# Optimization experiments

Measured on AMD Instinct MI355X. Metric: run time of the kernel, lower is better.

Reference implementation:

```python
import math
import jax, jax.numpy as jnp
from jax import lax

D_MODEL = 1024
BATCH = 2
SEQ = 8192
DEPTH = 4

N_MIXERS = 3
MIXER_ORDER = ('gla', 'diff', 'sgu')
EPS = 1e-6
NEG_INF = -1e30
D_FF = 4 * D_MODEL

GLA_HEADS = 4
GLA_DK = D_MODEL // 2
GLA_DV = D_MODEL
GLA_HK = GLA_DK // GLA_HEADS
GLA_HV = GLA_DV // GLA_HEADS
GLA_RANK = 16
GLA_GATE_NORM = 16.0
GLA_CHUNK = 64
GLA_IN = 2 * GLA_DK + 2 * GLA_DV

DIFF_HEAD_DIM = 64
DIFF_HEADS = D_MODEL // (2 * DIFF_HEAD_DIM)
DIFF_QBLOCK = 128
DIFF_IN = 4 * DIFF_HEADS * DIFF_HEAD_DIM + 2 * DIFF_HEADS * DIFF_HEAD_DIM

SGU_CHUNK = 128
SGU_WIDTH = D_MODEL
SGU_GROUPS = 8
SGU_GROUP_DIM = SGU_WIDTH // SGU_GROUPS


def rmsnorm(x, g):
    xf = x.astype(jnp.float32)
    y = xf * lax.rsqrt(jnp.mean(xf * xf, axis=-1, keepdims=True) + EPS)
    return (y * g.astype(jnp.float32)).astype(x.dtype)


def head_rms(o):
    return o * lax.rsqrt(jnp.mean(o * o, axis=-1, keepdims=True) + EPS)


def alibi_slopes(n_heads):
    return 2.0 ** (-8.0 * jnp.arange(1, n_heads + 1, dtype=jnp.float32) / n_heads)


def gla_mixer(h, w_in, gate_w1, gate_w2, gate_b, head_norm, w_out):
    B, T, _ = h.shape
    C = GLA_CHUNK
    nC = T // C
    f32 = jnp.float32
    proj = h @ w_in
    q, k, v, g = jnp.split(proj, [GLA_DK, 2 * GLA_DK, 2 * GLA_DK + GLA_DV], axis=-1)
    log_a = jax.nn.log_sigmoid(((h @ gate_w1) @ gate_w2 + gate_b).astype(f32)) / GLA_GATE_NORM

    def chunked(t, d):
        return t.reshape(B, nC, C, GLA_HEADS, d).transpose(0, 3, 1, 2, 4).astype(f32)

    q = chunked(q, GLA_HK) * (GLA_HK ** -0.5)
    k = chunked(k, GLA_HK)
    v = chunked(v, GLA_HV)
    b = jnp.cumsum(chunked(log_a, GLA_HK), axis=3)
    b_last = b[:, :, :, -1:, :]
    q_dec = q * jnp.exp(b)
    k_inv = k * jnp.exp(-b)
    k_to_end = k * jnp.exp(b_last - b)
    causal = jnp.tril(jnp.ones((C, C), dtype=bool))
    att = jnp.where(causal, jnp.einsum('bhncd,bhnsd->bhncs', q_dec, k_inv), 0.0)
    o_intra = jnp.einsum('bhncs,bhnsv->bhncv', att, v)
    kv = jnp.einsum('bhncd,bhncv->bhndv', k_to_end, v)
    decay = jnp.exp(b_last[:, :, :, 0, :])

    def step(S, inp):
        kv_n, dec_n = inp
        return dec_n[..., None] * S + kv_n, S

    S0 = jnp.zeros((B, GLA_HEADS, GLA_HK, GLA_HV), f32)
    _, S_prev = lax.scan(step, S0, (kv.transpose(2, 0, 1, 3, 4), decay.transpose(2, 0, 1, 3)))
    S_prev = S_prev.transpose(1, 2, 0, 3, 4)
    o = o_intra + jnp.einsum('bhncd,bhndv->bhncv', q_dec, S_prev)
    o = head_rms(o) * head_norm.astype(f32)
    o = o.transpose(0, 2, 3, 1, 4).reshape(B, T, GLA_DV)
    o = o * jax.nn.silu(g.astype(f32))
    return o.astype(h.dtype) @ w_out


def diff_mixer(h, w_in, lq1, lk1, lq2, lk2, head_norm, w_out, layer_idx):
    B, T, _ = h.shape
    H, Dh, QB = DIFF_HEADS, DIFF_HEAD_DIM, DIFF_QBLOCK
    nQ = T // QB
    f32 = jnp.float32
    lambda_init = 0.8 - 0.6 * math.exp(-0.3 * layer_idx)
    lam = (jnp.exp(jnp.sum(lq1.astype(f32) * lk1.astype(f32)))
           - jnp.exp(jnp.sum(lq2.astype(f32) * lk2.astype(f32))) + lambda_init)
    proj = h @ w_in
    q, k, v = jnp.split(proj, [2 * H * Dh, 4 * H * Dh], axis=-1)
    q = q.reshape(B, T, H, 2, Dh) * (Dh ** -0.5)
    k = k.reshape(B, T, H, 2, Dh)
    v = v.reshape(B, T, H, 2 * Dh)
    slopes = alibi_slopes(H)[:, None, None, None]
    pos_k = jnp.arange(T)
    q_blocks = jnp.moveaxis(q.reshape(B, nQ, QB, H, 2, Dh), 1, 0)

    def attend_block(args):
        q_blk, blk = args
        pos_q = blk * QB + jnp.arange(QB)
        dist = pos_q[:, None] - pos_k[None, :]
        s = jnp.einsum('bqhrd,bkhrd->bhrqk', q_blk, k).astype(f32)
        s = jnp.where(dist >= 0, s - slopes * dist.astype(f32), NEG_INF)
        p = jax.nn.softmax(s, axis=-1)
        p = p[:, :, 0] - lam * p[:, :, 1]
        return jnp.einsum('bhqk,bkhv->bqhv', p.astype(v.dtype), v)

    o = lax.map(attend_block, (q_blocks, jnp.arange(nQ)))
    o = jnp.moveaxis(o, 0, 1).reshape(B, T, H, 2 * Dh).astype(f32)
    o = head_rms(o) * head_norm.astype(f32) * (1.0 - lambda_init)
    return o.reshape(B, T, H * 2 * Dh).astype(h.dtype) @ w_out


def sgu_mixer(h, w_in, b_in, v_norm, w_s, b_s, w_out):
    B, T, _ = h.shape
    C = SGU_CHUNK
    nC = T // C
    uv = jax.nn.gelu(h @ w_in + b_in)
    u, v = jnp.split(uv, 2, axis=-1)
    v = rmsnorm(v, v_norm)
    vc = v.reshape(B, nC, C, SGU_GROUPS, SGU_GROUP_DIM)
    w = w_s * jnp.tril(jnp.ones((C, C), w_s.dtype))
    s = jnp.einsum('gts,bnsgd->bntgd', w, vc) + b_s.T[:, :, None]
    return (u * s.reshape(B, T, SGU_WIDTH)) @ w_out


def sq_relu_mlp(h, w1, w2):
    a = jax.nn.relu(h @ w1)
    return (a * a) @ w2


def setup_inputs(seed: int = 0) -> dict:
    key = jax.random.key(seed)
    keys = iter(jax.random.split(key, 64))

    def nrm(shape, scale):
        return scale * jax.random.normal(next(keys), shape, jnp.float32)

    def gain(n):
        return 1.0 + 0.05 * jax.random.normal(next(keys), (n,), jnp.float32)

    inp = {'x': jax.random.normal(next(keys), (BATCH, SEQ, D_MODEL), jnp.float32)}
    for i in range(DEPTH):
        p = 'l%d_' % i
        kind = MIXER_ORDER[i % N_MIXERS]
        inp[p + 'norm1'] = gain(D_MODEL)
        if kind == 'gla':
            inp[p + 'w_in'] = nrm((D_MODEL, GLA_IN), D_MODEL ** -0.5)
            inp[p + 'gate_w1'] = nrm((D_MODEL, GLA_RANK), D_MODEL ** -0.5)
            inp[p + 'gate_w2'] = nrm((GLA_RANK, GLA_DK), GLA_RANK ** -0.5)
            inp[p + 'gate_b'] = nrm((GLA_DK,), 0.1)
            inp[p + 'head_norm'] = gain(GLA_HV)
            inp[p + 'w_out'] = nrm((GLA_DV, D_MODEL), GLA_DV ** -0.5)
        elif kind == 'diff':
            inp[p + 'w_in'] = nrm((D_MODEL, DIFF_IN), D_MODEL ** -0.5)
            for nm in ('lambda_q1', 'lambda_k1', 'lambda_q2', 'lambda_k2'):
                inp[p + nm] = nrm((DIFF_HEAD_DIM,), 0.1)
            inp[p + 'head_norm'] = gain(2 * DIFF_HEAD_DIM)
            inp[p + 'w_out'] = nrm((2 * DIFF_HEADS * DIFF_HEAD_DIM, D_MODEL), D_MODEL ** -0.5)
        else:
            inp[p + 'w_in'] = nrm((D_MODEL, 2 * SGU_WIDTH), D_MODEL ** -0.5)
            inp[p + 'b_in'] = nrm((2 * SGU_WIDTH,), 0.02)
            inp[p + 'v_norm'] = gain(SGU_WIDTH)
            inp[p + 'w_s'] = nrm((SGU_GROUPS, SGU_CHUNK, SGU_CHUNK), 0.5 * SGU_CHUNK ** -0.5)
            inp[p + 'b_s'] = 1.0 + nrm((SGU_GROUPS, SGU_CHUNK), 0.05)
            inp[p + 'w_out'] = nrm((SGU_WIDTH, D_MODEL), SGU_WIDTH ** -0.5)
        inp[p + 'norm2'] = gain(D_MODEL)
        inp[p + 'mlp_w1'] = nrm((D_MODEL, D_FF), D_MODEL ** -0.5)
        inp[p + 'mlp_w2'] = nrm((D_FF, D_MODEL), D_FF ** -0.5)
    inp['final_norm'] = gain(D_MODEL)
    return inp


def reference(x,
              l0_norm1, l0_w_in, l0_gate_w1, l0_gate_w2, l0_gate_b, l0_head_norm, l0_w_out,
              l0_norm2, l0_mlp_w1, l0_mlp_w2,
              l1_norm1, l1_w_in, l1_lambda_q1, l1_lambda_k1, l1_lambda_q2, l1_lambda_k2,
              l1_head_norm, l1_w_out, l1_norm2, l1_mlp_w1, l1_mlp_w2,
              l2_norm1, l2_w_in, l2_b_in, l2_v_norm, l2_w_s, l2_b_s, l2_w_out,
              l2_norm2, l2_mlp_w1, l2_mlp_w2,
              l3_norm1, l3_w_in, l3_gate_w1, l3_gate_w2, l3_gate_b, l3_head_norm, l3_w_out,
              l3_norm2, l3_mlp_w1, l3_mlp_w2,
              final_norm):
    layers = (
        (l0_norm1, lambda h: gla_mixer(h, l0_w_in, l0_gate_w1, l0_gate_w2, l0_gate_b, l0_head_norm, l0_w_out),
         l0_norm2, l0_mlp_w1, l0_mlp_w2),
        (l1_norm1, lambda h: diff_mixer(h, l1_w_in, l1_lambda_q1, l1_lambda_k1, l1_lambda_q2, l1_lambda_k2,
                                        l1_head_norm, l1_w_out, 1),
         l1_norm2, l1_mlp_w1, l1_mlp_w2),
        (l2_norm1, lambda h: sgu_mixer(h, l2_w_in, l2_b_in, l2_v_norm, l2_w_s, l2_b_s, l2_w_out),
         l2_norm2, l2_mlp_w1, l2_mlp_w2),
        (l3_norm1, lambda h: gla_mixer(h, l3_w_in, l3_gate_w1, l3_gate_w2, l3_gate_b, l3_head_norm, l3_w_out),
         l3_norm2, l3_mlp_w1, l3_mlp_w2),
    )
    for i in range(DEPTH):
        norm1, mixer, norm2, w1, w2 = layers[i]
        x = x + mixer(rmsnorm(x, norm1))
        x = x + sq_relu_mlp(rmsnorm(x, norm2), w1, w2)
    return rmsnorm(x, final_norm)
```

## Files before the change

kernel.hip:

```cpp
#include <hip/hip_runtime.h>
#include <hip/hip_cooperative_groups.h>
#include <cstdio>
#include <cstdint>
namespace cg = cooperative_groups;

#ifndef MK_ONE_LAUNCH
#define MK_ONE_LAUNCH 1
#endif

#define GAS __attribute__((address_space(1)))
#define LAS __attribute__((address_space(3)))
typedef unsigned short bf16;
typedef unsigned v4u __attribute__((ext_vector_type(4)));
typedef unsigned v2u __attribute__((ext_vector_type(2)));
typedef float f32x4 __attribute__((ext_vector_type(4)));

constexpr int NB = 2, T = 8192, D = 1024, NTOK = NB * T, FF = 4096;
constexpr float EPS = 1e-6f;
constexpr float LOG2E = 1.4426950408889634f;
constexpr int NWAVES = 8, NTHR = 512;
constexpr int K_GLA = 0, K_DIFF = 1, K_SGU = 2;
constexpr int GLA_H = 4, GLA_HK = 128, GLA_HV = 256, GLA_C = 64, GLA_NC = T / GLA_C;
constexpr int GLA_PITCH = 3584;
constexpr int DIFF_H = 8, DIFF_PITCH = 3072;
// ... 1187 lines not shown
        w0.x = pk2(o[0] * rs * hn[0], o[1] * rs * hn[1]); w0.y = pk2(o[2] * rs * hn[2], o[3] * rs * hn[3]); w0.z = pk2(o[4] * rs * hn[4], o[5] * rs * hn[5]); w0.w = pk2(o[6] * rs * hn[6], o[7] * rs * hn[7]);
        w1.x = pk2(o[8] * rs * hn[8], o[9] * rs * hn[9]); w1.y = pk2(o[10] * rs * hn[10], o[11] * rs * hn[11]); w1.z = pk2(o[12] * rs * hn[12], o[13] * rs * hn[13]); w1.w = pk2(o[14] * rs * hn[14], o[15] * rs * hn[15]);
        bf16* op = proj + (size_t)row * DIFF_PITCH + h * 128 + sub * 16;
        *(v4u*)op = w0; *(v4u*)(op + 8) = w1;
    }
}

typedef short mbf16x8 __attribute__((ext_vector_type(8)));
typedef short ms16x4 __attribute__((ext_vector_type(4)));
typedef float mf32x16 __attribute__((ext_vector_type(16)));
#define MFMA32(a, b, c) __builtin_amdgcn_mfma_f32_32x32x16_bf16(a, b, c, 0, 0, 0)
__device__ __forceinline__ int crow32(int r, int hi) { return (r & 3) + 8 * (r >> 2) + 4 * hi; }
__device__ __forceinline__ mbf16x8 frag_rk(const LAS unsigned char* base, int stride, int row0, int k0, int lane) {
    return *(const LAS mbf16x8*)(base + (row0 + (lane & 31)) * stride + (k0 + 8 * (lane >> 5)) * 2);
}
__device__ __forceinline__ mbf16x8 frag_kn(const LAS unsigned char* base, int stride, int k0, int n0, int lane) {
    const int i = lane & 15, g = lane >> 4;
    const LAS unsigned char* p = base + (k0 + 8 * (g >> 1) + (i >> 2)) * stride + (n0 + 16 * (g & 1) + 4 * (i & 3)) * 2;
    const ms16x4 lo = __builtin_bit_cast(ms16x4, __builtin_amdgcn_ds_read_tr16_b64_v4i16((LAS ms16x4*)p));
    const ms16x4 hi = __builtin_bit_cast(ms16x4, __builtin_amdgcn_ds_read_tr16_b64_v4i16((LAS ms16x4*)(p + 4 * stride)));
    return (mbf16x8){lo[0], lo[1], lo[2], lo[3], hi[0], hi[1], hi[2], hi[3]};
}
__device__ __forceinline__ mf32x16 zero16() { mf32x16 z;
#pragma unroll
    for (int r = 0; r < 16; ++r) z[r] = 0.f; return z; }

__device__ __forceinline__ void phase_sgu_mfma(LAS unsigned char* lds, const Ctx& a, const LayerP& P, int vcu, int G, bool dummy = false) {
    const int tid = otid(), lane = tid & 63, wave = __builtin_amdgcn_readfirstlane(tid >> 6);
    bf16* proj = (bf16*)(a.ws + WS_H); const float* vssq = (const float*)(a.ws + WS_VSSQ);
    const float* v_norm = P.e1; const float* w_s = P.e2; const float* b_s = P.e3;
    constexpr int SA = 272, SV = 320, SO = 132;
    LAS unsigned char* WA = lds;
    LAS unsigned char* VV = lds + 128 * SA;
    LAS float* RS = (LAS float*)(lds + 128 * SA + 128 * SV);
    LAS float* OS = (LAS float*)lds;
    const int tm = wave & 3, nh = wave >> 2, hi = lane >> 5;
    for (int u = vcu; u < NB * (T / SGU_C) * SGU_G; u += G) {
        const int g = u % SGU_G, bc = u / SGU_G;
        const int row0 = bc * SGU_C;
        if (tid < 128) RS[tid] = row_rstd(vssq, row0 + tid);
#pragma unroll
        for (int i = 0; i < 4; ++i) { const int ch = tid + NTHR * i, r = ch >> 4, c16 = ch & 15;
            const v4u w = *(const v4u*)(proj + (size_t)(row0 + r) * SGU_PITCH + 1024 + g * 128 + c16 * 8);
            *(LAS v4u*)(VV + r * SV + c16 * 16) = w; }
        __syncthreads();
#pragma unroll
        for (int i = 0; i < 8; ++i) { const int idx = tid + NTHR * i, t = idx >> 5, s4 = (idx & 31) * 4;
            const f32x4 w = *(const f32x4*)(w_s + (size_t)g * 16384 + t * 128 + s4);
            const float x0 = (s4 + 0 <= t) ? w.x * RS[s4 + 0] : 0.f, x1 = (s4 + 1 <= t) ? w.y * RS[s4 + 1] : 0.f, x2 = (s4 + 2 <= t) ? w.z * RS[s4 + 2] : 0.f, x3 = (s4 + 3 <= t) ? w.w * RS[s4 + 3] : 0.f;
            v2u o; o.x = pk2(x0, x1); o.y = pk2(x2, x3); *(LAS v2u*)(WA + t * SA + s4 * 2) = o; }
        __syncthreads();
        mf32x16 acc0 = zero16(), acc1 = zero16();
        for (int ks = 0; ks < 2 * (tm + 1); ++ks) {
            const mbf16x8 af = frag_rk(WA, SA, 32 * tm, 16 * ks, lane);
            const mbf16x8 b0 = frag_kn(VV, SV, 16 * ks, 64 * nh, lane), b1 = frag_kn(VV, SV, 16 * ks, 64 * nh + 32, lane);
            acc0 = MFMA32(af, b0, acc0); acc1 = MFMA32(af, b1, acc1);
        }
        __syncthreads();
#pragma unroll
        for (int r = 0; r < 16; ++r) { const int row = 32 * tm + crow32(r, hi);
            OS[row * SO + 64 * nh + (lane & 31)] = acc0[r]; OS[row * SO + 64 * nh + 32 + (lane & 31)] = acc1[r]; }
        __syncthreads();
#pragma unroll
        for (int i = 0; i < 4; ++i) { const int ch = tid + NTHR * i, t = ch >> 4, c8 = (ch & 15) * 8;
            const f32x4 s0 = *(const LAS f32x4*)(OS + t * SO + c8), s1 = *(const LAS f32x4*)(OS + t * SO + c8 + 4);
            const f32x4 n0 = *(const f32x4*)(v_norm + g * 128 + c8), n1 = *(const f32x4*)(v_norm + g * 128 + c8 + 4);
            const float bs = b_s[g * 128 + t];
            bf16* up = proj + (size_t)(row0 + t) * SGU_PITCH + g * 128 + c8;
            const v4u uw = *(const v4u*)up;
            v4u o;
            o.x = pk2(bflo(uw.x) * (n0.x * s0.x + bs), bfhi(uw.x) * (n0.y * s0.y + bs)); o.y = pk2(bflo(uw.y) * (n0.z * s0.z + bs), bfhi(uw.y) * (n0.w * s0.w + bs));
            o.z = pk2(bflo(uw.z) * (n1.x * s1.x + bs), bfhi(uw.z) * (n1.y * s1.y + bs)); o.w = pk2(bflo(uw.w) * (n1.z * s1.z + bs), bfhi(uw.w) * (n1.w * s1.w + bs));
            if (dummy) *(v4u*)((bf16*)(a.ws + WS_XB) + (size_t)(row0 + t) * 1024 + g * 128 + c8) = o; else *(v4u*)up = o; }
        __syncthreads();
    }
}

__device__ __forceinline__ void phase_gla_kv_mfma(LAS unsigned char* lds, const Ctx& a, int vcu, int G) {
    const int tid = otid(), lane = tid & 63, wave = __builtin_amdgcn_readfirstlane(tid >> 6), hi = lane >> 5;
    const bf16* proj = (const bf16*)(a.ws + WS_H); bf16* state = (bf16*)(a.ws + WS_STATE); float* dec = (float*)(a.ws + WS_DEC);
    constexpr int SV = 576, SK = 320, SS = 272;
    LAS unsigned char* VV = lds;
    LAS unsigned char* KE = lds + 64 * SV;
    LAS unsigned char* ST = lds;
    LAS float* TOT = (LAS float*)(lds + 256 * SS);
    for (int u = vcu; u < NB * GLA_H * GLA_NC; u += G) {
        const int n = u % GLA_NC, bh = u / GLA_NC, h = bh % GLA_H, b = bh / GLA_H;
        const int row0 = b * T + n * GLA_C;
        GlaCum c; gla_cumsum(c, proj, row0, h, TOT, tid);
        const int cp = tid & 63, part = tid >> 6;
#pragma unroll
        for (int i = 0; i < 8; ++i) { const int t = 8 * part + i; const unsigned w = *(const unsigned*)(proj + (size_t)(row0 + t) * GLA_PITCH + 512 + h * 128 + 2 * cp);
            *(LAS unsigned*)(KE + t * SK + 4 * cp) = pk2(bflo(w) * __expf(c.tot0 - c.b0[i]), bfhi(w) * __expf(c.tot1 - c.b1[i])); }
        if (part == 0) { dec[(size_t)u * 128 + 2 * cp] = __expf(c.tot0); dec[(size_t)u * 128 + 2 * cp + 1] = __expf(c.tot1); }
#pragma unroll
        for (int i = 0; i < 4; ++i) { const int ch = tid + NTHR * i, r = ch >> 5, c16 = ch & 31;
            *(LAS v4u*)(VV + r * SV + c16 * 16) = *(const v4u*)(proj + (size_t)(row0 + r) * GLA_PITCH + 1024 + h * 256 + c16 * 8); }
        __syncthreads();
        mf32x16 acc[4];
#pragma unroll
        for (int nt = 0; nt < 4; ++nt) acc[nt] = zero16();
#pragma unroll
        for (int ks = 0; ks < 4; ++ks) { const mbf16x8 af = frag_kn(VV, SV, 16 * ks, 32 * wave, lane);
#pragma unroll
            for (int nt = 0; nt < 4; ++nt) { const mbf16x8 bfr = frag_kn(KE, SK, 16 * ks, 32 * nt, lane); acc[nt] = MFMA32(af, bfr, acc[nt]); } }
        __syncthreads();
#pragma unroll
        for (int nt = 0; nt < 4; ++nt)
#pragma unroll
            for (int r = 0; r < 16; ++r) *(LAS bf16*)(ST + (32 * wave + crow32(r, hi)) * SS + (32 * nt + (lane & 31)) * 2) = (bf16)f2bf(acc[nt][r]);
        __syncthreads();
#pragma unroll
        for (int i = 0; i < 8; ++i) { const int ch = tid + NTHR * i, vd = ch >> 4, c16 = ch & 15;
            *(v4u*)(state + ((size_t)u * 256 + vd) * 128 + c16 * 8) = *(const LAS v4u*)(ST + vd * SS + c16 * 16); }
        __syncthreads();
    }
}
__device__ __forceinline__ void phase_gla_out_mfma(LAS unsigned char* lds, const Ctx& a, const LayerP& P, int vcu, int G, bool dummy = false) {
    const int tid = otid(), lane = tid & 63, wave = __builtin_amdgcn_readfirstlane(tid >> 6), hi = lane >> 5;
    bf16* proj = (bf16*)(a.ws + WS_H); const bf16* state = (const bf16*)(a.ws + WS_STATE);
    const float* head_norm = P.e3;
    constexpr int SQ = 272, SA = 144, SV = 576, SO = 260;
    LAS unsigned char* QD = lds;
    LAS unsigned char* KI = lds + 64 * SQ;
    LAS unsigned char* AT = lds + 2 * 64 * SQ;
    LAS unsigned char* VV = lds + 2 * 64 * SQ + 64 * SA;
    LAS float* TOT = (LAS float*)(lds + 80896);
    LAS float* OS = (LAS float*)lds;
    for (int u = vcu; u < NB * GLA_H * GLA_NC; u += G) {
        const int n = u % GLA_NC, bh = u / GLA_NC, h = bh % GLA_H, b = bh / GLA_H;
        const int row0 = b * T + n * GLA_C;
        mbf16x8 sfr[8];
        { const bf16* sp = state + ((size_t)u * 256 + 32 * wave + (lane & 31)) * 128 + 8 * hi;
#pragma unroll
          for (int ks = 0; ks < 8; ++ks) sfr[ks] = *(const mbf16x8*)(sp + 16 * ks); }
        GlaCum c; gla_cumsum(c, proj, row0, h, TOT, tid);
        const int cp = tid & 63, part = tid >> 6;
#pragma unroll
        for (int i = 0; i < 8; ++i) { const int t = 8 * part + i;
            const unsigned wq = *(const unsigned*)(proj + (size_t)(row0 + t) * GLA_PITCH + h * 128 + 2 * cp);
            const unsigned wk = *(const unsigned*)(proj + (size_t)(row0 + t) * GLA_PITCH + 512 + h * 128 + 2 * cp);
            const float e0 = __expf(c.b0[i]), e1 = __expf(c.b1[i]);
            *(LAS unsigned*)(QD + t * SQ + 4 * cp) = pk2(bflo(wq) * 0.08838834764831845f * e0, bfhi(wq) * 0.08838834764831845f * e1);
            *(LAS unsigned*)(KI + t * SQ + 4 * cp) = pk2(bflo(wk) / e0, bfhi(wk) / e1); }
#pragma unroll
        for (int i = 0; i < 4; ++i) { const int ch = tid + NTHR * i, r = ch >> 5, c16 = ch & 31;
            *(LAS v4u*)(VV + r * SV + c16 * 16) = *(const v4u*)(proj + (size_t)(row0 + r) * GLA_PITCH + 1024 + h * 256 + c16 * 8); }
        __syncthreads();
        if (wave < 4) {
            const int mi = wave >> 1, ni = wave & 1;
            mf32x16 at = zero16();
            if (!(mi == 0 && ni == 1)) {
#pragma unroll
                for (int ks = 0; ks < 8; ++ks) at = MFMA32(frag_rk(QD, SQ, 32 * mi, 16 * ks, lane), frag_rk(KI, SQ, 32 * ni, 16 * ks, lane), at);
            }
#pragma unroll
            for (int r = 0; r < 16; ++r) { const int cc = 32 * mi + crow32(r, hi), ss = 32 * ni + (lane & 31);
                *(LAS bf16*)(AT + cc * SA + ss * 2) = (bf16)f2bf((ss <= cc) ? at[r] : 0.f); }
        }
        __syncthreads();
        mf32x16 acc[2]; acc[0] = zero16(); acc[1] = zero16();
#pragma unroll
        for (int ks = 0; ks < 4; ++ks) { const mbf16x8 bfr = frag_kn(VV, SV, 16 * ks, 32 * wave, lane);
            if (ks < 2) acc[0] = MFMA32(frag_rk(AT, SA, 0, 16 * ks, lane), bfr, acc[0]);
            acc[1] = MFMA32(frag_rk(AT, SA, 32, 16 * ks, lane), bfr, acc[1]); }
#pragma unroll
        for (int ks = 0; ks < 8; ++ks) { acc[0] = MFMA32(frag_rk(QD, SQ, 0, 16 * ks, lane), sfr[ks], acc[0]); acc[1] = MFMA32(frag_rk(QD, SQ, 32, 16 * ks, lane), sfr[ks], acc[1]); }
        __syncthreads();
#pragma unroll
        for (int mi = 0; mi < 2; ++mi)
#pragma unroll
            for (int r = 0; r < 16; ++r) OS[(32 * mi + crow32(r, hi)) * SO + 32 * wave + (lane & 31)] = acc[mi][r];
        __syncthreads();
#pragma unroll
        for (int p = 0; p < 4; ++p) { const int cc = p * 16 + wave * 2 + hi, c8 = (lane & 31) * 8;
            const f32x4 s0 = *(const LAS f32x4*)(OS + cc * SO + c8), s1 = *(const LAS f32x4*)(OS + cc * SO + c8 + 4);
            float ss = (s0.x * s0.x + s0.y * s0.y) + (s0.z * s0.z + s0.w * s0.w) + (s1.x * s1.x + s1.y * s1.y) + (s1.z * s1.z + s1.w * s1.w);
            ss += __shfl_xor(ss, 1); ss += __shfl_xor(ss, 2); ss += __shfl_xor(ss, 4); ss += __shfl_xor(ss, 8); ss += __shfl_xor(ss, 16);
            const float rs = __builtin_amdgcn_rsqf(ss * (1.0f / 256.0f) + EPS);
            const f32x4 n0 = *(const f32x4*)(head_norm + c8), n1 = *(const f32x4*)(head_norm + c8 + 4);
            const v4u gw = *(const v4u*)(proj + (size_t)(row0 + cc) * GLA_PITCH + 2048 + h * 256 + c8);
            const float gg[8] = {bflo(gw.x), bfhi(gw.x), bflo(gw.y), bfhi(gw.y), bflo(gw.z), bfhi(gw.z), bflo(gw.w), bfhi(gw.w)};
            const float ov[8] = {s0.x * n0.x, s0.y * n0.y, s0.z * n0.z, s0.w * n0.w, s1.x * n1.x, s1.y * n1.y, s1.z * n1.z, s1.w * n1.w};
            float o[8];
#pragma unroll
            for (int j = 0; j < 8; ++j) o[j] = ov[j] * rs * (gg[j] * __builtin_amdgcn_rcpf(1.f + __builtin_amdgcn_exp2f(-gg[j] * LOG2E)));
            v4u w; w.x = pk2(o[0], o[1]); w.y = pk2(o[2], o[3]); w.z = pk2(o[4], o[5]); w.w = pk2(o[6], o[7]);
            if (dummy) *(v4u*)((bf16*)(a.ws + WS_XB) + (size_t)(row0 + cc) * 1024 + h * 256 + c8) = w;
            else *(v4u*)(proj + (size_t)(row0 + cc) * GLA_PITCH + 1024 + h * 256 + c8) = w; }
        __syncthreads();
    }
}
#ifndef USE_MFMA_SGU
#define USE_MFMA_SGU 1
#endif
#ifndef USE_MFMA_GLA
#define USE_MFMA_GLA 1
#endif

constexpr int PH_PER_LAYER = 8, NPHASE = 4 * PH_PER_LAYER + 1;
__host__ __device__ inline bool phase_is_noop(int ph) {
    if (ph >= 4 * PH_PER_LAYER) return false;
    const int L = ph / PH_PER_LAYER, s = ph % PH_PER_LAYER;
    const bool gla = (L == 0 || L == 3), diff = (L == 1);
    return (s == 3 && !gla && !diff) || (s == 4 && !gla);
}

#ifndef PROBE_KIND
#define PROBE_KIND 0
#endif
#ifndef PROBE_REP
#define PROBE_REP 2
#endif
template <int L> __device__ __forceinline__ LayerP layer_params_ct(const CAS cfptr* in) {
    constexpr int base = (L == 0) ? 1 : (L == 1) ? 11 : (L == 2) ? 22 : 32;
    constexpr int kind = (L == 1) ? K_DIFF : (L == 2) ? K_SGU : K_GLA;
    constexpr int sh = (kind == K_DIFF) ? 1 : 0;
    LayerP p; p.kind = kind;
    p.norm1 = in[base]; p.w_in = in[base + 1];
    p.e0 = in[base + 2]; p.e1 = in[base + 3]; p.e2 = in[base + 4]; p.e3 = in[base + 5]; p.e4 = in[base + 6];
    p.w_out = in[base + 6 + sh]; p.norm2 = in[base + 7 + sh]; p.w1 = in[base + 8 + sh]; p.w2 = in[base + 9 + sh];
    p.nin = (kind == K_GLA) ? GLA_PITCH : (kind == K_DIFF) ? DIFF_PITCH : SGU_PITCH;
    p.mixoff = (kind == K_GLA) ? 1024 : 0;
    return p;
}
__device__ __forceinline__ void seam_xcd(const CAS Args* ap, LAS unsigned char* lds_k) {
#if PROBE_KIND == 1
    for (int br = 0; br < PROBE_REP; ++br)
#endif
    { XcdBarrier bb; bb.bar = (unsigned*)(ap->ws + WS_CTL) + 4096; bb.x = xb_xcc_id(); bb.st = (volatile LAS unsigned*)(lds_k + MISC_OFF) + 8; xcd_barrier(bb); }
}
#define PH_BEGIN(PK) { const int nrep_ = (PROBE_KIND == (PK) && (PK) != 0) ? PROBE_REP : 1; \
    for (int rep_ = 0; rep_ < nrep_; ++rep_) { \
    int vcu = vcu0, G = G0; asm volatile("" : "+s"(vcu), "+s"(G)); \
    LAS unsigned char* lds = lds_k; asm volatile("" : "+s"(lds)); \
    const CAS Args* ap = (const CAS Args*)__builtin_amdgcn_kernarg_segment_ptr(); asm volatile("" : "+s"(ap)); \
    Ctx args; args.in0 = ap->in[0]; args.in42 = ap->in[42]; args.out = ap->out; args.ws = ap->ws; \
    bf16* Wb = (bf16*)(args.ws + WS_W); bf16* XB = (bf16*)(args.ws + WS_XB); bf16* HB = (bf16*)(args.ws + WS_H); \
    float* SSQ = (float*)(args.ws + WS_SSQ); float* VSSQ = (float*)(args.ws + WS_VSSQ); \
    const LayerP P = layer_params_ct<L>((const CAS cfptr*)ap); \
    (void)Wb; (void)XB; (void)HB; (void)SSQ; (void)VSSQ; (void)P; (void)vcu; (void)G; (void)lds;
#define PH_END_SEAM   seam_xcd(ap, lds_k); } }
#define PH_END_NOSEAM } }

template <int L> __device__ __forceinline__ void run_layer(LAS unsigned char* lds_k, int vcu0, int G0) {
    constexpr int kind = (L == 1) ? K_DIFF : (L == 2) ? K_SGU : K_GLA;
    PH_BEGIN(5) phase_conv(lds, args, P, L, vcu, G);
    if (L == 0) { if (rep_ + 1 == nrep_) cg::this_grid().sync(); else seam_xcd(ap, lds_k); } else seam_xcd(ap, lds_k);
    PH_END_NOSEAM
    PH_BEGIN(3) { EpiIn E{kind, HB, SSQ, (kind == K_GLA) ? P.e2 : P.e0, VSSQ, (unsigned*)(args.ws + WS_CTL) + CW_QKMAX}; run_gemm(lds, XB, D, Wb + WOFF_IN, NTOK, P.nin, D, E, vcu, G); } PH_END_SEAM
    if constexpr (kind == K_GLA) {
        PH_BEGIN(4) phase_gla_kv_mfma(lds, args, vcu, G); PH_END_SEAM
        PH_BEGIN(0) phase_gla_scan(args, vcu, G); PH_END_SEAM
        PH_BEGIN(9) phase_gla_out_mfma(lds, args, P, vcu, G, rep_ + 1 < nrep_); PH_END_SEAM
    } else if constexpr (kind == K_DIFF) {
        PH_BEGIN(7)
            if (rep_ > 0) { if (blockIdx.x == 0 && otid() == 0) __hip_atomic_store((unsigned*)(ap->ws + WS_CTL) + CW_QUEUE, 0u, RLX_AGENT); seam_xcd(ap, lds_k); }
            phase_diff_mfma((char*)lds_raw, lds, args, vcu, G);
        PH_END_SEAM
        PH_BEGIN(6) phase_diff_combine(args, P, vcu, G); PH_END_SEAM
    } else {
        PH_BEGIN(10) phase_sgu_mfma(lds, args, P, vcu, G, rep_ + 1 < nrep_); PH_END_SEAM
    }
    PH_BEGIN(L == 0 ? 8 : 0) { EpiRes E{(L == 0) ? args.in0 : args.out, args.out, XB, SSQ}; run_gemm(lds, HB + P.mixoff, P.nin, Wb + WOFF_OUT, NTOK, D, D, E, vcu, G); } PH_END_SEAM
    PH_BEGIN(2) { EpiHid E{HB, SSQ}; run_gemm(lds, XB, D, Wb + WOFF_1, NTOK, FF, D, E, vcu, G); } PH_END_SEAM
    PH_BEGIN(0) { EpiRes E{args.out, args.out, XB, SSQ}; run_gemm(lds, HB, FF, Wb + WOFF_2, NTOK, D, FF, E, vcu, G); } PH_END_SEAM
}

__global__ void __launch_bounds__(NTHR, 2) trunk_fwd(Args kargs) {
    LAS unsigned char* const lds_k = (LAS unsigned char*)lds_raw;
    const int G0 = gridDim.x; const int bx = blockIdx.x;
    const int vcu0 = (G0 % 8 == 0) ? (bx % 8) * (G0 / 8) + bx / 8 : bx;
    { const int tid = threadIdx.x;
      for (int u = tid; u < (LDS_BYTES - LDSCTL_OFF) / 4; u += NTHR) ((LAS unsigned*)(lds_k + LDSCTL_OFF))[u] = 0u;
      __syncthreads();
      if ((tid & 63) == 0) ((LAS unsigned*)(lds_k + TIDTAB_OFF))[hw_slot()] = (unsigned)(tid >> 6);
      __syncthreads(); }
    (void)xcd_barrier_post((unsigned*)(kargs.ws + WS_CTL) + 4096, (volatile LAS unsigned*)(lds_k + MISC_OFF) + 8);
    run_layer<0>(lds_k, vcu0, G0);
    run_layer<1>(lds_k, vcu0, G0);
    run_layer<2>(lds_k, vcu0, G0);
    run_layer<3>(lds_k, vcu0, G0);
    { int vcu = vcu0, G = G0; asm volatile("" : "+s"(vcu), "+s"(G));
      const CAS Args* ap = (const CAS Args*)__builtin_amdgcn_kernarg_segment_ptr(); asm volatile("" : "+s"(ap));
      Ctx args; args.in0 = ap->in[0]; args.in42 = ap->in[42]; args.out = ap->out; args.ws = ap->ws;
      phase_final(args, vcu, G); }
}
// ... 24 lines not shown
```

Measured before the change: 2.441 ms.

## Add two-level GLA chunk grouping and register prefetch in SGU/GLA phases

Introduces a two-level GLA scheme in which each work unit handles a group of four chunks and carries the recurrent state in registers across them. This shrinks the global inter-chunk state scan and the state stored to and reloaded from memory by the group factor. It is enabled by default. Separately, the SGU phase now prefetches the next tile's inputs into registers, applies the row rstd to V instead of to the causal weight matrix, and skips rebuilding that weight matrix when the group is unchanged. The old GLA phases gain next-tile register prefetch. The cost is more serial MFMA work per unit, fewer parallel units, and higher register and LDS pressure.

New measurement: 2.363 ms. 1.03x faster.

```diff
diff --git a/kernel.hip b/kernel.hip
--- a/kernel.hip
+++ b/kernel.hip
@@ -1243,23 +1243,42 @@
     constexpr int SA = 272, SV = 320, SO = 132;
     LAS unsigned char* WA = lds;
     LAS unsigned char* VV = lds + 128 * SA;
-    LAS float* RS = (LAS float*)(lds + 128 * SA + 128 * SV);
-    LAS float* OS = (LAS float*)lds;
+    LAS float* OS = (LAS float*)(lds + 128 * SA);
+    LAS float* RS = (LAS float*)(lds + 128 * SA + 128 * SO * 4);
     const int tm = wave & 3, nh = wave >> 2, hi = lane >> 5;
-    for (int u = vcu; u < NB * (T / SGU_C) * SGU_G; u += G) {
+    constexpr int NU = NB * (T / SGU_C) * SGU_G;
+    int g_res = -1;
+    v4u vraw[4]; float rsraw = 0.f;
+    #define SGU_LOAD_RAW(uu) do{ const int g_ = (uu) % SGU_G, row0_ = ((uu) / SGU_G) * SGU_C; \
+        _Pragma("unroll") for (int i = 0; i < 4; ++i) { const int ch = tid + NTHR * i, r = ch >> 4, c16 = ch & 15; \
+            vraw[i] = *(const v4u*)(proj + (size_t)(row0_ + r) * SGU_PITCH + 1024 + g_ * 128 + c16 * 8); } \
+        if (tid < 128) rsraw = row_rstd(vssq, row0_ + tid); }while(0)
+    if (vcu < NU) SGU_LOAD_RAW(vcu);
+    for (int u = vcu; u < NU; u += G) {
         const int g = u % SGU_G, bc = u / SGU_G;
         const int row0 = bc * SGU_C;
-        if (tid < 128) RS[tid] = row_rstd(vssq, row0 + tid);
-#pragma unroll
-        for (int i = 0; i < 4; ++i) { const int ch = tid + NTHR * i, r = ch >> 4, c16 = ch & 15;
-            const v4u w = *(const v4u*)(proj + (size_t)(row0 + r) * SGU_PITCH + 1024 + g * 128 + c16 * 8);
-            *(LAS v4u*)(VV + r * SV + c16 * 16) = w; }
-        __syncthreads();
-#pragma unroll
-        for (int i = 0; i < 8; ++i) { const int idx = tid + NTHR * i, t = idx >> 5, s4 = (idx & 31) * 4;
-            const f32x4 w = *(const f32x4*)(w_s + (size_t)g * 16384 + t * 128 + s4);
-            const float x0 = (s4 + 0 <= t) ? w.x * RS[s4 + 0] : 0.f, x1 = (s4 + 1 <= t) ? w.y * RS[s4 + 1] : 0.f, x2 = (s4 + 2 <= t) ? w.z * RS[s4 + 2] : 0.f, x3 = (s4 + 3 <= t) ? w.w * RS[s4 + 3] : 0.f;
-            v2u o; o.x = pk2(x0, x1); o.y = pk2(x2, x3); *(LAS v2u*)(WA + t * SA + s4 * 2) = o; }
+        if (tid < 128) RS[tid] = rsraw;
+        v4u vcur[4];
+#pragma unroll
+        for (int i = 0; i < 4; ++i) vcur[i] = vraw[i];
+        v4u uw[4];
+#pragma unroll
+        for (int i = 0; i < 4; ++i) { const int ch = tid + NTHR * i, t = ch >> 4, c8 = (ch & 15) * 8; uw[i] = *(const v4u*)(proj + (size_t)(row0 + t) * SGU_PITCH + g * 128 + c8); }
+        if (g != g_res) {
+#pragma unroll
+            for (int i = 0; i < 8; ++i) { const int idx = tid + NTHR * i, t = idx >> 5, s4 = (idx & 31) * 4;
+                const f32x4 w = *(const f32x4*)(w_s + (size_t)g * 16384 + t * 128 + s4);
+                v2u o; o.x = pk2((s4 + 0 <= t) ? w.x : 0.f, (s4 + 1 <= t) ? w.y : 0.f); o.y = pk2((s4 + 2 <= t) ? w.z : 0.f, (s4 + 3 <= t) ? w.w : 0.f);
+                *(LAS v2u*)(WA + t * SA + s4 * 2) = o; }
+            g_res = g;
+        }
+        if (u + G < NU) SGU_LOAD_RAW(u + G);
+        __syncthreads();
+#pragma unroll
+        for (int i = 0; i < 4; ++i) { const int ch = tid + NTHR * i, r = ch >> 4, c16 = ch & 15; const float rs = RS[r];
+            v4u o; o.x = pk2(bflo(vcur[i].x) * rs, bfhi(vcur[i].x) * rs); o.y = pk2(bflo(vcur[i].y) * rs, bfhi(vcur[i].y) * rs);
+            o.z = pk2(bflo(vcur[i].z) * rs, bfhi(vcur[i].z) * rs); o.w = pk2(bflo(vcur[i].w) * rs, bfhi(vcur[i].w) * rs);
+            *(LAS v4u*)(VV + r * SV + c16 * 16) = o; }
         __syncthreads();
         mf32x16 acc0 = zero16(), acc1 = zero16();
         for (int ks = 0; ks < 2 * (tm + 1); ++ks) {
@@ -1278,15 +1297,42 @@
             const f32x4 n0 = *(const f32x4*)(v_norm + g * 128 + c8), n1 = *(const f32x4*)(v_norm + g * 128 + c8 + 4);
             const float bs = b_s[g * 128 + t];
             bf16* up = proj + (size_t)(row0 + t) * SGU_PITCH + g * 128 + c8;
-            const v4u uw = *(const v4u*)up;
+            const v4u uwv = uw[i];
             v4u o;
-            o.x = pk2(bflo(uw.x) * (n0.x * s0.x + bs), bfhi(uw.x) * (n0.y * s0.y + bs)); o.y = pk2(bflo(uw.y) * (n0.z * s0.z + bs), bfhi(uw.y) * (n0.w * s0.w + bs));
-            o.z = pk2(bflo(uw.z) * (n1.x * s1.x + bs), bfhi(uw.z) * (n1.y * s1.y + bs)); o.w = pk2(bflo(uw.w) * (n1.z * s1.z + bs), bfhi(uw.w) * (n1.w * s1.w + bs));
+            o.x = pk2(bflo(uwv.x) * (n0.x * s0.x + bs), bfhi(uwv.x) * (n0.y * s0.y + bs)); o.y = pk2(bflo(uwv.y) * (n0.z * s0.z + bs), bfhi(uwv.y) * (n0.w * s0.w + bs));
+            o.z = pk2(bflo(uwv.z) * (n1.x * s1.x + bs), bfhi(uwv.z) * (n1.y * s1.y + bs)); o.w = pk2(bflo(uwv.w) * (n1.z * s1.z + bs), bfhi(uwv.w) * (n1.w * s1.w + bs));
             if (dummy) *(v4u*)((bf16*)(a.ws + WS_XB) + (size_t)(row0 + t) * 1024 + g * 128 + c8) = o; else *(v4u*)up = o; }
         __syncthreads();
     }
-}
-
+    #undef SGU_LOAD_RAW
+}
+
+struct GlaRaw { unsigned la[8], q[8], k[8]; v4u v[4]; };
+__device__ __forceinline__ void gla_load_raw(GlaRaw& r, const bf16* proj, int u, int tid, bool want_q) {
+    const int n = u % GLA_NC, bh = u / GLA_NC, h = bh % GLA_H, b = bh / GLA_H, row0 = b * T + n * GLA_C;
+    const int cp = tid & 63, part = tid >> 6;
+#pragma unroll
+    for (int i = 0; i < 8; ++i) { const bf16* base = proj + (size_t)(row0 + 8 * part + i) * GLA_PITCH + h * 128 + 2 * cp;
+        r.la[i] = *(const unsigned*)(base + 3072); r.k[i] = *(const unsigned*)(base + 512); r.q[i] = want_q ? *(const unsigned*)base : 0u; }
+#pragma unroll
+    for (int i = 0; i < 4; ++i) { const int ch = tid + NTHR * i, rr = ch >> 5, c16 = ch & 31;
+        r.v[i] = *(const v4u*)(proj + (size_t)(row0 + rr) * GLA_PITCH + 1024 + h * 256 + c16 * 8); }
+}
+__device__ __forceinline__ void gla_cumsum_raw(GlaCum& c, const GlaRaw& r, LAS float* TOT, int tid) {
+    const int cp = tid & 63, part = tid >> 6;
+#pragma unroll
+    for (int i = 0; i < 8; ++i) { c.b0[i] = bflo(r.la[i]); c.b1[i] = bfhi(r.la[i]); }
+#pragma unroll
+    for (int i = 1; i < 8; ++i) { c.b0[i] += c.b0[i - 1]; c.b1[i] += c.b1[i - 1]; }
+    TOT[part * 128 + 2 * cp] = c.b0[7]; TOT[part * 128 + 2 * cp + 1] = c.b1[7];
+    __syncthreads();
+    float o0 = 0.f, o1 = 0.f, t0 = 0.f, t1 = 0.f;
+#pragma unroll
+    for (int p = 0; p < 8; ++p) { const float x0 = TOT[p * 128 + 2 * cp], x1 = TOT[p * 128 + 2 * cp + 1]; if (p < part) { o0 += x0; o1 += x1; } t0 += x0; t1 += x1; }
+#pragma unroll
+    for (int i = 0; i < 8; ++i) { c.b0[i] += o0; c.b1[i] += o1; }
+    c.tot0 = t0; c.tot1 = t1;
+}
 __device__ __forceinline__ void phase_gla_kv_mfma(LAS unsigned char* lds, const Ctx& a, int vcu, int G) {
     const int tid = otid(), lane = tid & 63, wave = __builtin_amdgcn_readfirstlane(tid >> 6), hi = lane >> 5;
     const bf16* proj = (const bf16*)(a.ws + WS_H); bf16* state = (bf16*)(a.ws + WS_STATE); float* dec = (float*)(a.ws + WS_DEC);
@@ -1295,18 +1341,20 @@
     LAS unsigned char* KE = lds + 64 * SV;
     LAS unsigned char* ST = lds;
     LAS float* TOT = (LAS float*)(lds + 256 * SS);
-    for (int u = vcu; u < NB * GLA_H * GLA_NC; u += G) {
-        const int n = u % GLA_NC, bh = u / GLA_NC, h = bh % GLA_H, b = bh / GLA_H;
-        const int row0 = b * T + n * GLA_C;
-        GlaCum c; gla_cumsum(c, proj, row0, h, TOT, tid);
+    constexpr int NU = NB * GLA_H * GLA_NC;
+    GlaRaw nxt; if (vcu < NU) gla_load_raw(nxt, proj, vcu, tid, false);
+    for (int u = vcu; u < NU; u += G) {
+        const GlaRaw cur = nxt;
+        if (u + G < NU) gla_load_raw(nxt, proj, u + G, tid, false);
+        GlaCum c; gla_cumsum_raw(c, cur, TOT, tid);
         const int cp = tid & 63, part = tid >> 6;
 #pragma unroll
-        for (int i = 0; i < 8; ++i) { const int t = 8 * part + i; const unsigned w = *(const unsigned*)(proj + (size_t)(row0 + t) * GLA_PITCH + 512 + h * 128 + 2 * cp);
+        for (int i = 0; i < 8; ++i) { const int t = 8 * part + i; const unsigned w = cur.k[i];
             *(LAS unsigned*)(KE + t * SK + 4 * cp) = pk2(bflo(w) * __expf(c.tot0 - c.b0[i]), bfhi(w) * __expf(c.tot1 - c.b1[i])); }
         if (part == 0) { dec[(size_t)u * 128 + 2 * cp] = __expf(c.tot0); dec[(size_t)u * 128 + 2 * cp + 1] = __expf(c.tot1); }
 #pragma unroll
         for (int i = 0; i < 4; ++i) { const int ch = tid + NTHR * i, r = ch >> 5, c16 = ch & 31;
-            *(LAS v4u*)(VV + r * SV + c16 * 16) = *(const v4u*)(proj + (size_t)(row0 + r) * GLA_PITCH + 1024 + h * 256 + c16 * 8); }
+            *(LAS v4u*)(VV + r * SV + c16 * 16) = cur.v[i]; }
         __syncthreads();
         mf32x16 acc[4];
 #pragma unroll
@@ -1338,25 +1386,32 @@
     LAS unsigned char* VV = lds + 2 * 64 * SQ + 64 * SA;
     LAS float* TOT = (LAS float*)(lds + 80896);
     LAS float* OS = (LAS float*)lds;
-    for (int u = vcu; u < NB * GLA_H * GLA_NC; u += G) {
+    constexpr int NU = NB * GLA_H * GLA_NC;
+    GlaRaw nxt; if (vcu < NU) gla_load_raw(nxt, proj, vcu, tid, true);
+    for (int u = vcu; u < NU; u += G) {
         const int n = u % GLA_NC, bh = u / GLA_NC, h = bh % GLA_H, b = bh / GLA_H;
         const int row0 = b * T + n * GLA_C;
+        const GlaRaw cur = nxt;
         mbf16x8 sfr[8];
         { const bf16* sp = state + ((size_t)u * 256 + 32 * wave + (lane & 31)) * 128 + 8 * hi;
 #pragma unroll
           for (int ks = 0; ks < 8; ++ks) sfr[ks] = *(const mbf16x8*)(sp + 16 * ks); }
-        GlaCum c; gla_cumsum(c, proj, row0, h, TOT, tid);
+        v4u gwv[4];
+#pragma unroll
+        for (int p = 0; p < 4; ++p) gwv[p] = *(const v4u*)(proj + (size_t)(row0 + p * 16 + wave * 2 + hi) * GLA_PITCH + 2048 + h * 256 + (lane & 31) * 8);
+        if (u + G < NU) gla_load_raw(nxt, proj, u + G, tid, true);
+        GlaCum c; gla_cumsum_raw(c, cur, TOT, tid);
         const int cp = tid & 63, part = tid >> 6;
 #pragma unroll
         for (int i = 0; i < 8; ++i) { const int t = 8 * part + i;
-            const unsigned wq = *(const unsigned*)(proj + (size_t)(row0 + t) * GLA_PITCH + h * 128 + 2 * cp);
-            const unsigned wk = *(const unsigned*)(proj + (size_t)(row0 + t) * GLA_PITCH + 512 + h * 128 + 2 * cp);
+            const unsigned wq = cur.q[i];
+            const unsigned wk = cur.k[i];
             const float e0 = __expf(c.b0[i]), e1 = __expf(c.b1[i]);
             *(LAS unsigned*)(QD + t * SQ + 4 * cp) = pk2(bflo(wq) * 0.08838834764831845f * e0, bfhi(wq) * 0.08838834764831845f * e1);
             *(LAS unsigned*)(KI + t * SQ + 4 * cp) = pk2(bflo(wk) / e0, bfhi(wk) / e1); }
 #pragma unroll
         for (int i = 0; i < 4; ++i) { const int ch = tid + NTHR * i, r = ch >> 5, c16 = ch & 31;
-            *(LAS v4u*)(VV + r * SV + c16 * 16) = *(const v4u*)(proj + (size_t)(row0 + r) * GLA_PITCH + 1024 + h * 256 + c16 * 8); }
+            *(LAS v4u*)(VV + r * SV + c16 * 16) = cur.v[i]; }
         __syncthreads();
         if (wave < 4) {
             const int mi = wave >> 1, ni = wave & 1;
@@ -1390,7 +1445,7 @@
             ss += __shfl_xor(ss, 1); ss += __shfl_xor(ss, 2); ss += __shfl_xor(ss, 4); ss += __shfl_xor(ss, 8); ss += __shfl_xor(ss, 16);
             const float rs = __builtin_amdgcn_rsqf(ss * (1.0f / 256.0f) + EPS);
             const f32x4 n0 = *(const f32x4*)(head_norm + c8), n1 = *(const f32x4*)(head_norm + c8 + 4);
-            const v4u gw = *(const v4u*)(proj + (size_t)(row0 + cc) * GLA_PITCH + 2048 + h * 256 + c8);
+            const v4u gw = gwv[p];
             const float gg[8] = {bflo(gw.x), bfhi(gw.x), bflo(gw.y), bfhi(gw.y), bflo(gw.z), bfhi(gw.z), bflo(gw.w), bfhi(gw.w)};
             const float ov[8] = {s0.x * n0.x, s0.y * n0.y, s0.z * n0.z, s0.w * n0.w, s1.x * n1.x, s1.y * n1.y, s1.z * n1.z, s1.w * n1.w};
             float o[8];
@@ -1402,6 +1457,201 @@
         __syncthreads();
     }
 }
+
+constexpr int GLA_GRP = 4, GLA_NG = GLA_NC / GLA_GRP;
+constexpr int GLA_NU2 = NB * GLA_H * GLA_NG;
+struct GlaRaw2 { unsigned la[8], q[8], k[8]; v4u v[4]; };
+__device__ __forceinline__ void gla2_load_raw(GlaRaw2& r, const bf16* proj, int row0, int h, int tid, bool want_q) {
+    const int cp = tid & 63, part = tid >> 6;
+#pragma unroll
+    for (int i = 0; i < 8; ++i) { const bf16* base = proj + (size_t)(row0 + 8 * part + i) * GLA_PITCH + h * 128 + 2 * cp;
+        r.la[i] = *(const unsigned*)(base + 3072); r.k[i] = *(const unsigned*)(base + 512); r.q[i] = want_q ? *(const unsigned*)base : 0u; }
+#pragma unroll
+    for (int i = 0; i < 4; ++i) { const int ch = tid + NTHR * i, rr = ch >> 5, c16 = ch & 31;
+        r.v[i] = *(const v4u*)(proj + (size_t)(row0 + rr) * GLA_PITCH + 1024 + h * 256 + c16 * 8); }
+}
+__device__ __forceinline__ void gla2_cumsum(GlaCum& c, const GlaRaw2& r, LAS float* TOT, int tid) {
+    const int cp = tid & 63, part = tid >> 6;
+#pragma unroll
+    for (int i = 0; i < 8; ++i) { c.b0[i] = bflo(r.la[i]); c.b1[i] = bfhi(r.la[i]); }
+#pragma unroll
+    for (int i = 1; i < 8; ++i) { c.b0[i] += c.b0[i - 1]; c.b1[i] += c.b1[i - 1]; }
+    TOT[part * 128 + 2 * cp] = c.b0[7]; TOT[part * 128 + 2 * cp + 1] = c.b1[7];
+    __syncthreads();
+    float o0 = 0.f, o1 = 0.f, t0 = 0.f, t1 = 0.f;
+#pragma unroll
+    for (int p = 0; p < 8; ++p) { const float x0 = TOT[p * 128 + 2 * cp], x1 = TOT[p * 128 + 2 * cp + 1]; if (p < part) { o0 += x0; o1 += x1; } t0 += x0; t1 += x1; }
+#pragma unroll
+    for (int i = 0; i < 8; ++i) { c.b0[i] += o0; c.b1[i] += o1; }
+    c.tot0 = t0; c.tot1 = t1;
+}
+__device__ __forceinline__ void gla2_state_update(mf32x16 (&S)[4], const LAS unsigned char* KE, const LAS unsigned char* VV, const LAS float* DEC, int wave, int lane, bool scale) {
+    const int hi = lane >> 5;
+    if (scale) {
+#pragma unroll
+        for (int kt = 0; kt < 4; ++kt)
+#pragma unroll
+            for (int rq = 0; rq < 4; ++rq) { const f32x4 d = *(const LAS f32x4*)(DEC + 32 * kt + 8 * rq + 4 * hi);
+                S[kt][4 * rq + 0] *= d.x; S[kt][4 * rq + 1] *= d.y; S[kt][4 * rq + 2] *= d.z; S[kt][4 * rq + 3] *= d.w; }
+    }
+#pragma unroll
+    for (int ks = 0; ks < 4; ++ks) { const mbf16x8 bfr = frag_kn(VV, 576, 16 * ks, 32 * wave, lane);
+#pragma unroll
+        for (int kt = 0; kt < 4; ++kt) S[kt] = MFMA32(frag_kn(KE, 320, 16 * ks, 32 * kt, lane), bfr, S[kt]); }
+}
+__device__ __forceinline__ void phase_gla2_kv(LAS unsigned char* lds, const Ctx& a, int vcu, int G) {
+    const int tid = otid(), lane = tid & 63, wave = __builtin_amdgcn_readfirstlane(tid >> 6), hi = lane >> 5;
+    const bf16* proj = (const bf16*)(a.ws + WS_H); bf16* state = (bf16*)(a.ws + WS_STATE); float* dec = (float*)(a.ws + WS_DEC);
+    LAS unsigned char* VV = lds;
+    LAS unsigned char* KE = lds + 36864;
+    LAS float* TOT = (LAS float*)(lds + 57344);
+    LAS float* DEC = (LAS float*)(lds + 61440);
+    const int cp = tid & 63, part = tid >> 6;
+    for (int u = vcu; u < GLA_NU2; u += G) {
+        const int grp = u % GLA_NG, bh = u / GLA_NG, h = bh % GLA_H, b = bh / GLA_H;
+        const int row0 = b * T + grp * (GLA_GRP * GLA_C);
+        mf32x16 S[4];
+#pragma unroll
+        for (int kt = 0; kt < 4; ++kt) S[kt] = zero16();
+        float sum0 = 0.f, sum1 = 0.f;
+#pragma unroll 1
+        for (int j = 0; j < GLA_GRP; ++j) {
+            GlaRaw2 cur; gla2_load_raw(cur, proj, row0 + j * GLA_C, h, tid, false);
+            GlaCum c; gla2_cumsum(c, cur, TOT, tid);
+#pragma unroll
+            for (int i = 0; i < 8; ++i) { const int t = 8 * part + i; const unsigned w = cur.k[i];
+                *(LAS unsigned*)(KE + t * 320 + 4 * cp) = pk2(bflo(w) * __expf(c.tot0 - c.b0[i]), bfhi(w) * __expf(c.tot1 - c.b1[i])); }
+            if (part == 0) { DEC[2 * cp] = __expf(c.tot0); DEC[2 * cp + 1] = __expf(c.tot1); sum0 += c.tot0; sum1 += c.tot1; }
+#pragma unroll
+            for (int i = 0; i < 4; ++i) { const int ch = tid + NTHR * i, r = ch >> 5, c16 = ch & 31; *(LAS v4u*)(VV + r * 576 + c16 * 16) = cur.v[i]; }
+            __syncthreads();
+            gla2_state_update(S, KE, VV, DEC, wave, lane, j > 0);
+            __syncthreads();
+        }
+        if (part == 0) { dec[(size_t)u * 128 + 2 * cp] = __expf(sum0); dec[(size_t)u * 128 + 2 * cp + 1] = __expf(sum1); }
+        bf16* sp = state + (size_t)u * 32768 + 32 * wave + (lane & 31);
+#pragma unroll
+        for (int kt = 0; kt < 4; ++kt)
+#pragma unroll
+            for (int r = 0; r < 16; ++r) sp[(size_t)(32 * kt + crow32(r, hi)) * 256] = (bf16)f2bf(S[kt][r]);
+    }
+}
+__device__ __forceinline__ void phase_gla2_scan(const Ctx& a, int vcu, int G) {
+    unsigned* state = (unsigned*)(a.ws + WS_STATE); const float* dec = (const float*)(a.ws + WS_DEC);
+    for (int gid = vcu * NTHR + otid(); gid < NB * GLA_H * 16384; gid += G * NTHR) {
+        const int bh = gid >> 14, e = gid & 16383, kd = e >> 7;
+        unsigned* sp = state + (size_t)bh * GLA_NG * 16384 + e;
+        const float* dp = dec + (size_t)bh * GLA_NG * 128 + kd;
+        float s0 = 0.f, s1 = 0.f;
+        for (int n0 = 0; n0 < GLA_NG; n0 += 8) {
+            unsigned w[8]; float d[8];
+#pragma unroll
+            for (int i = 0; i < 8; ++i) { w[i] = sp[(size_t)(n0 + i) * 16384]; d[i] = dp[(n0 + i) * 128]; }
+#pragma unroll
+            for (int i = 0; i < 8; ++i) { sp[(size_t)(n0 + i) * 16384] = pk2(s0, s1); s0 = d[i] * s0 + bflo(w[i]); s1 = d[i] * s1 + bfhi(w[i]); }
+        }
+    }
+}
+__device__ __forceinline__ void phase_gla2_out(LAS unsigned char* lds, const Ctx& a, const LayerP& P, int vcu, int G, bool dummy = false) {
+    const int tid = otid(), lane = tid & 63, wave = __builtin_amdgcn_readfirstlane(tid >> 6), hi = lane >> 5;
+    bf16* proj = (bf16*)(a.ws + WS_H); const bf16* state = (const bf16*)(a.ws + WS_STATE);
+    const float* head_norm = P.e3;
+    constexpr int SQ = 272, SA = 144, SV = 576, SO = 260;
+    LAS unsigned char* QD = lds;
+    LAS unsigned char* KI = lds + 17408;
+    LAS unsigned char* AT = lds + 34816;
+    LAS unsigned char* VV = lds + 44032;
+    LAS unsigned char* KE = lds + 80896;
+    LAS float* TOT = (LAS float*)(lds + 101376);
+    LAS float* DEC = (LAS float*)(lds + 105472);
+    LAS float* OS = (LAS float*)lds;
+    const int cp = tid & 63, part = tid >> 6;
+    for (int u = vcu; u < GLA_NU2; u += G) {
+        const int grp = u % GLA_NG, bh = u / GLA_NG, h = bh % GLA_H, b = bh / GLA_H;
+        const int rowg = b * T + grp * (GLA_GRP * GLA_C);
+        mf32x16 S[4];
+        { const bf16* sp = state + (size_t)u * 32768 + 32 * wave + (lane & 31);
+#pragma unroll
+          for (int kt = 0; kt < 4; ++kt)
+#pragma unroll
+              for (int r = 0; r < 16; ++r) S[kt][r] = bf2f(sp[(size_t)(32 * kt + crow32(r, hi)) * 256]); }
+#pragma unroll 1
+        for (int j = 0; j < GLA_GRP; ++j) {
+            const int row0 = rowg + j * GLA_C;
+            GlaRaw2 cur; gla2_load_raw(cur, proj, row0, h, tid, true);
+            v4u gwv[4];
+#pragma unroll
+            for (int p = 0; p < 4; ++p) gwv[p] = *(const v4u*)(proj + (size_t)(row0 + p * 16 + wave * 2 + hi) * GLA_PITCH + 2048 + h * 256 + (lane & 31) * 8);
+            GlaCum c; gla2_cumsum(c, cur, TOT, tid);
+#pragma unroll
+            for (int i = 0; i < 8; ++i) { const int t = 8 * part + i;
+                const unsigned wq = cur.q[i], wk = cur.k[i];
+                const float e0 = __expf(c.b0[i]), e1 = __expf(c.b1[i]);
+                *(LAS unsigned*)(QD + t * SQ + 4 * cp) = pk2(bflo(wq) * 0.08838834764831845f * e0, bfhi(wq) * 0.08838834764831845f * e1);
+                *(LAS unsigned*)(KI + t * SQ + 4 * cp) = pk2(bflo(wk) * __builtin_amdgcn_rcpf(e0), bfhi(wk) * __builtin_amdgcn_rcpf(e1));
+                *(LAS unsigned*)(KE + t * 320 + 4 * cp) = pk2(bflo(wk) * __expf(c.tot0 - c.b0[i]), bfhi(wk) * __expf(c.tot1 - c.b1[i])); }
+            if (part == 0) { DEC[2 * cp] = __expf(c.tot0); DEC[2 * cp + 1] = __expf(c.tot1); }
+#pragma unroll
+            for (int i = 0; i < 4; ++i) { const int ch = tid + NTHR * i, r = ch >> 5, c16 = ch & 31; *(LAS v4u*)(VV + r * SV + c16 * 16) = cur.v[i]; }
+            __syncthreads();
+            if (wave < 4) {
+                const int mi = wave >> 1, ni = wave & 1;
+                mf32x16 at = zero16();
+                if (!(mi == 0 && ni == 1)) {
+#pragma unroll
+                    for (int ks = 0; ks < 8; ++ks) at = MFMA32(frag_rk(QD, SQ, 32 * mi, 16 * ks, lane), frag_rk(KI, SQ, 32 * ni, 16 * ks, lane), at);
+                }
+#pragma unroll
+                for (int r = 0; r < 16; ++r) { const int cc = 32 * mi + crow32(r, hi), ss = 32 * ni + (lane & 31);
+                    *(LAS bf16*)(AT + cc * SA + ss * 2) = (bf16)f2bf((ss <= cc) ? at[r] : 0.f); }
+            }
+            __syncthreads();
+            mf32x16 acc[2]; acc[0] = zero16(); acc[1] = zero16();
+#pragma unroll
+            for (int ks = 0; ks < 4; ++ks) { const mbf16x8 bfr = frag_kn(VV, SV, 16 * ks, 32 * wave, lane);
+                if (ks < 2) acc[0] = MFMA32(frag_rk(AT, SA, 0, 16 * ks, lane), bfr, acc[0]);
+                acc[1] = MFMA32(frag_rk(AT, SA, 32, 16 * ks, lane), bfr, acc[1]); }
+#pragma unroll
+            for (int kt = 0; kt < 4; ++kt)
+#pragma unroll
+                for (int sx = 0; sx < 2; ++sx) {
+                    v4u bw; bw.x = pk2(S[kt][8 * sx + 0], S[kt][8 * sx + 1]); bw.y = pk2(S[kt][8 * sx + 2], S[kt][8 * sx + 3]); bw.z = pk2(S[kt][8 * sx + 4], S[kt][8 * sx + 5]); bw.w = pk2(S[kt][8 * sx + 6], S[kt][8 * sx + 7]);
+                    const mbf16x8 bfr = __builtin_bit_cast(mbf16x8, bw);
+#pragma unroll
+                    for (int mi = 0; mi < 2; ++mi) { const LAS unsigned char* qp = QD + (32 * mi + (lane & 31)) * SQ + (32 * kt + 16 * sx + 4 * hi) * 2;
+                        const v2u a0 = *(const LAS v2u*)qp, a1 = *(const LAS v2u*)(qp + 16);
+                        v4u aw; aw.x = a0.x; aw.y = a0.y; aw.z = a1.x; aw.w = a1.y;
+                        acc[mi] = MFMA32(__builtin_bit_cast(mbf16x8, aw), bfr, acc[mi]); } }
+            if (j + 1 < GLA_GRP) gla2_state_update(S, KE, VV, DEC, wave, lane, true);
+            __syncthreads();
+#pragma unroll
+            for (int mi = 0; mi < 2; ++mi)
+#pragma unroll
+                for (int r = 0; r < 16; ++r) OS[(32 * mi + crow32(r, hi)) * SO + 32 * wave + (lane & 31)] = acc[mi][r];
+            __syncthreads();
+#pragma unroll
+            for (int p = 0; p < 4; ++p) { const int cc = p * 16 + wave * 2 + hi, c8 = (lane & 31) * 8;
+                const f32x4 s0 = *(const LAS f32x4*)(OS + cc * SO + c8), s1 = *(const LAS f32x4*)(OS + cc * SO + c8 + 4);
+                float ss = (s0.x * s0.x + s0.y * s0.y) + (s0.z * s0.z + s0.w * s0.w) + (s1.x * s1.x + s1.y * s1.y) + (s1.z * s1.z + s1.w * s1.w);
+                ss += __shfl_xor(ss, 1); ss += __shfl_xor(ss, 2); ss += __shfl_xor(ss, 4); ss += __shfl_xor(ss, 8); ss += __shfl_xor(ss, 16);
+                const float rs = __builtin_amdgcn_rsqf(ss * (1.0f / 256.0f) + EPS);
+                const f32x4 n0 = *(const f32x4*)(head_norm + c8), n1 = *(const f32x4*)(head_norm + c8 + 4);
+                const v4u gw = gwv[p];
+                const float gg[8] = {bflo(gw.x), bfhi(gw.x), bflo(gw.y), bfhi(gw.y), bflo(gw.z), bfhi(gw.z), bflo(gw.w), bfhi(gw.w)};
+                const float ov[8] = {s0.x * n0.x, s0.y * n0.y, s0.z * n0.z, s0.w * n0.w, s1.x * n1.x, s1.y * n1.y, s1.z * n1.z, s1.w * n1.w};
+                float o[8];
+#pragma unroll
+                for (int jj = 0; jj < 8; ++jj) o[jj] = ov[jj] * rs * (gg[jj] * __builtin_amdgcn_rcpf(1.f + __builtin_amdgcn_exp2f(-gg[jj] * LOG2E)));
+                v4u w; w.x = pk2(o[0], o[1]); w.y = pk2(o[2], o[3]); w.z = pk2(o[4], o[5]); w.w = pk2(o[6], o[7]);
+                if (dummy) *(v4u*)((bf16*)(a.ws + WS_XB) + (size_t)(row0 + cc) * 1024 + h * 256 + c8) = w;
+                else *(v4u*)(proj + (size_t)(row0 + cc) * GLA_PITCH + 1024 + h * 256 + c8) = w; }
+            __syncthreads();
+        }
+    }
+}
+#ifndef GLA_TWO_LEVEL
+#define GLA_TWO_LEVEL 1
+#endif
 #ifndef USE_MFMA_SGU
 #define USE_MFMA_SGU 1
 #endif
@@ -1461,9 +1711,15 @@
     PH_END_NOSEAM
     PH_BEGIN(3) { EpiIn E{kind, HB, SSQ, (kind == K_GLA) ? P.e2 : P.e0, VSSQ, (unsigned*)(args.ws + WS_CTL) + CW_QKMAX}; run_gemm(lds, XB, D, Wb + WOFF_IN, NTOK, P.nin, D, E, vcu, G); } PH_END_SEAM
     if constexpr (kind == K_GLA) {
+#if GLA_TWO_LEVEL
+        PH_BEGIN(4) phase_gla2_kv(lds, args, vcu, G); PH_END_SEAM
+        PH_BEGIN(0) phase_gla2_scan(args, vcu, G); PH_END_SEAM
+        PH_BEGIN(9) phase_gla2_out(lds, args, P, vcu, G, rep_ + 1 < nrep_); PH_END_SEAM
+#else
         PH_BEGIN(4) phase_gla_kv_mfma(lds, args, vcu, G); PH_END_SEAM
         PH_BEGIN(0) phase_gla_scan(args, vcu, G); PH_END_SEAM
         PH_BEGIN(9) phase_gla_out_mfma(lds, args, P, vcu, G, rep_ + 1 < nrep_); PH_END_SEAM
+#endif
     } else if constexpr (kind == K_DIFF) {
         PH_BEGIN(7)
             if (rep_ > 0) { if (blockIdx.x == 0 && otid() == 0) __hip_atomic_store((unsigned*)(ap->ws + WS_CTL) + CW_QUEUE, 0u, RLX_AGENT); seam_xcd(ap, lds_k); }
```
